# Performance work log

Measured on AMD Instinct MI355X. Metric: run time of the kernel, lower is better.

The kernel has to match this reference:

```python
"""Interleaved hybrid decoder trunk: 4 residual layers alternating two causal token mixers.

Layer i uses mixer (i mod 2): even layers run an S5-style complex-diagonal state-space
mixer, odd layers run MoBA-style block-sparse attention with learned block choice.
Each layer is: h <- h + OutProj( Mixer(InProj(RMSNorm(h))) * SiLU(gate) ), where the
single combined input projection yields the mixer's inputs and a SiLU gate path.

Input  x: (BATCH, SEQ, D_MODEL) float32
Output  : (BATCH, SEQ, D_MODEL) float32
"""
import jax, jax.numpy as jnp
from jax import lax
import numpy as np

D_MODEL = 1024
BATCH = 1
SEQ = 16384
DEPTH = 4

N_MIXERS = 2
N_SSM_LAYERS = (DEPTH + 1) // 2
N_ATTN_LAYERS = DEPTH // 2
SSM_WIDTH = D_MODEL
SSM_GROUP = 16
SSM_GROUPS = SSM_WIDTH // SSM_GROUP
SSM_STATE = 64
DT_MIN = 1e-3
DT_MAX = 1e-1
HEAD_DIM = 128
N_HEADS = D_MODEL // HEAD_DIM
ATTN_WIDTH = N_HEADS * HEAD_DIM
ROT_DIM = HEAD_DIM // 4
ROPE_THETA = 500000.0
MOBA_BLOCK = 256
MOBA_TOPK = 3
Q_CHUNK = 128
NORM_EPS = 1e-6


def rms_norm(x, g):
    xf = x.astype(jnp.float32)
    y = xf * lax.rsqrt(jnp.mean(xf * xf, axis=-1, keepdims=True) + NORM_EPS)
    return (y * g.astype(jnp.float32)).astype(x.dtype)


def partial_rotary(x, pos):
    half = ROT_DIM // 2
    inv_freq = ROPE_THETA ** (-(jnp.arange(half, dtype=jnp.float32) * 2.0) / ROT_DIM)
    ang = pos.astype(jnp.float32)[:, None] * inv_freq[None, :]
    cos, sin = jnp.cos(ang), jnp.sin(ang)
    xf = x.astype(jnp.float32)
    x1, x2, rest = xf[..., :half], xf[..., half:ROT_DIM], xf[..., ROT_DIM:]
    out = jnp.concatenate([x1 * cos - x2 * sin, x2 * cos + x1 * sin, rest], axis=-1)
    return out.astype(x.dtype)


def _complex_linear_combine(e1, e2):
    a1r, a1i, b1r, b1i = e1
    a2r, a2i, b2r, b2i = e2
    ar = a2r * a1r - a2i * a1i
    ai = a2r * a1i + a2i * a1r
    br = a2r * b1r - a2i * b1i + b2r
    bi = a2r * b1i + a2i * b1r + b2i
    return (ar, ai, br, bi)


def s5_mixer(h, w_in, a_re, a_im, log_dt, b_re, b_im, c_re, c_im, d_skip, w_glu, b_glu, w_out):
    bsz, seq, _ = h.shape
    proj = h @ w_in
    u, z = proj[..., :SSM_WIDTH], proj[..., SSM_WIDTH:]
    uf = u.astype(jnp.float32)
    ug = uf.reshape(bsz, seq, SSM_GROUPS, SSM_GROUP)
    dt = jnp.exp(log_dt.astype(jnp.float32))[:, None]
    lr, li = a_re.astype(jnp.float32), a_im.astype(jnp.float32)
    mag = jnp.exp(lr * dt)
    ab_re, ab_im = mag * jnp.cos(li * dt), mag * jnp.sin(li * dt)
    den = lr * lr + li * li
    nr, ni = ab_re - 1.0, ab_im
    f_re = (nr * lr + ni * li) / den
    f_im = (ni * lr - nr * li) / den
    bu_re = jnp.einsum('blgc,gpc->blgp', ug, b_re.astype(jnp.float32))
    bu_im = jnp.einsum('blgc,gpc->blgp', ug, b_im.astype(jnp.float32))
    in_re = f_re * bu_re - f_im * bu_im
    in_im = f_re * bu_im + f_im * bu_re
    a_re_t = jnp.broadcast_to(ab_re, in_re.shape)
    a_im_t = jnp.broadcast_to(ab_im, in_re.shape)
    _, _, s_re, s_im = lax.associative_scan(
        _complex_linear_combine, (a_re_t, a_im_t, in_re, in_im), axis=1)
    y = (jnp.einsum('blgp,gcp->blgc', s_re, c_re.astype(jnp.float32))
         - jnp.einsum('blgp,gcp->blgc', s_im, c_im.astype(jnp.float32)))
    y = y.reshape(bsz, seq, SSM_WIDTH) + d_skip.astype(jnp.float32) * uf
    y = jax.nn.gelu(y)
    y = y * jax.nn.sigmoid(y @ w_glu.astype(jnp.float32) + b_glu.astype(jnp.float32))
    y = y.astype(h.dtype) * jax.nn.silu(z)
    return y @ w_out


def moba_mixer(h, w_in, q_gain, k_gain, w_out):
    bsz, seq, _ = h.shape
    proj = h @ w_in
    q, k, v, z = jnp.split(proj, 4, axis=-1)

    def heads(t):
        return t.reshape(bsz, seq, N_HEADS, HEAD_DIM).transpose(0, 2, 1, 3)

    pos = jnp.arange(seq)
    q = partial_rotary(rms_norm(heads(q), q_gain), pos)
    k = partial_rotary(rms_norm(heads(k), k_gain), pos)
    v = heads(v)
    n_blocks = -(-seq // MOBA_BLOCK)
    pad = n_blocks * MOBA_BLOCK - seq
    k_pad = jnp.pad(k, ((0, 0), (0, 0), (0, pad), (0, 0)))
    v_pad = jnp.pad(v, ((0, 0), (0, 0), (0, pad), (0, 0)))
    k_blocks = k_pad.reshape(bsz, N_HEADS, n_blocks, MOBA_BLOCK, HEAD_DIM)
    v_blocks = v_pad.reshape(bsz, N_HEADS, n_blocks, MOBA_BLOCK, HEAD_DIM)
    k_mean = jnp.mean(k_blocks.astype(jnp.float32), axis=3)
    top_k = min(MOBA_TOPK, n_blocks)
    scale = HEAD_DIM ** -0.5
    b_idx = jnp.arange(bsz)[:, None, None, None]
    h_idx = jnp.arange(N_HEADS)[None, :, None, None]
    blk_ids = jnp.arange(n_blocks)
    key_off = jnp.arange(MOBA_BLOCK)

    def chunk(c):
        start = c * Q_CHUNK
        qc = lax.dynamic_slice_in_dim(q, start, Q_CHUNK, axis=2).astype(jnp.float32)
        own = start // MOBA_BLOCK
        q_pos = start + jnp.arange(Q_CHUNK)
        gate = jnp.einsum('bhqd,bhnd->bhqn', qc, k_mean)
        gate = jnp.where(blk_ids[None, None, None, :] < own, gate, -jnp.inf)
        _, sel = lax.top_k(gate, top_k)
        sel_valid = sel < own
        k_sel = k_blocks[b_idx, h_idx, sel].astype(jnp.float32)
        v_sel = v_blocks[b_idx, h_idx, sel].astype(jnp.float32)
        s_sel = jnp.einsum('bhqd,bhqnkd->bhqnk', qc, k_sel) * scale
        s_sel = jnp.where(sel_valid[..., None], s_sel, -jnp.inf)
        k_own = lax.dynamic_slice_in_dim(k_pad, own * MOBA_BLOCK, MOBA_BLOCK, axis=2).astype(jnp.float32)
        v_own = lax.dynamic_slice_in_dim(v_pad, own * MOBA_BLOCK, MOBA_BLOCK, axis=2).astype(jnp.float32)
        s_own = jnp.einsum('bhqd,bhkd->bhqk', qc, k_own) * scale
        causal = (own * MOBA_BLOCK + key_off)[None, :] <= q_pos[:, None]
        s_own = jnp.where(causal, s_own, -jnp.inf)
        logits = jnp.concatenate(
            [s_own, s_sel.reshape(bsz, N_HEADS, Q_CHUNK, top_k * MOBA_BLOCK)], axis=-1)
        p = jax.nn.softmax(logits, axis=-1)
        p_own = p[..., :MOBA_BLOCK]
        p_sel = p[..., MOBA_BLOCK:].reshape(bsz, N_HEADS, Q_CHUNK, top_k, MOBA_BLOCK)
        o = (jnp.einsum('bhqk,bhkd->bhqd', p_own, v_own)
             + jnp.einsum('bhqnk,bhqnkd->bhqd', p_sel, v_sel))
        return o.astype(h.dtype)

    out = lax.map(chunk, jnp.arange(seq // Q_CHUNK))
    out = out.transpose(1, 0, 3, 2, 4).reshape(bsz, seq, ATTN_WIDTH)
    return (out * jax.nn.silu(z)) @ w_out


def setup_inputs(seed: int = 0) -> dict:
    key = jax.random.key(seed)
    ks = jax.random.split(key, 20)
    f32 = jnp.float32
    na, nb = N_SSM_LAYERS, N_ATTN_LAYERS
    G, P, C = SSM_GROUPS, SSM_STATE, SSM_GROUP
    x = jax.random.normal(ks[0], (BATCH, SEQ, D_MODEL), f32)
    norm_g = 1.0 + 0.02 * jax.random.normal(ks[1], (DEPTH, D_MODEL), f32)
    ssm_w_in = jax.random.normal(ks[2], (na, D_MODEL, 2 * SSM_WIDTH), f32) * D_MODEL ** -0.5
    ssm_a_re = -0.5 + 0.01 * jax.random.normal(ks[3], (na, G, P), f32)
    ssm_a_im = (jnp.pi * jnp.arange(P, dtype=f32))[None, None, :] + 0.01 * jax.random.normal(ks[4], (na, G, P), f32)
    ssm_log_dt = jax.random.uniform(ks[5], (na, G), f32, minval=float(np.log(DT_MIN)), maxval=float(np.log(DT_MAX)))
    ssm_b_re = jax.random.normal(ks[6], (na, G, P, C), f32) * (2 * C) ** -0.5
    ssm_b_im = jax.random.normal(ks[7], (na, G, P, C), f32) * (2 * C) ** -0.5
    ssm_c_re = jax.random.normal(ks[8], (na, G, C, P), f32) * P ** -0.5
    ssm_c_im = jax.random.normal(ks[9], (na, G, C, P), f32) * P ** -0.5
    ssm_d = jax.random.normal(ks[10], (na, SSM_WIDTH), f32)
    ssm_w_glu = jax.random.normal(ks[11], (na, SSM_WIDTH, SSM_WIDTH), f32) * SSM_WIDTH ** -0.5
    ssm_b_glu = 0.01 * jax.random.normal(ks[12], (na, SSM_WIDTH), f32)
    ssm_w_out = jax.random.normal(ks[13], (na, SSM_WIDTH, D_MODEL), f32) * SSM_WIDTH ** -0.5
    attn_w_in = jax.random.normal(ks[14], (nb, D_MODEL, 4 * ATTN_WIDTH), f32) * D_MODEL ** -0.5
    attn_q_gain = 1.0 + 0.02 * jax.random.normal(ks[15], (nb, HEAD_DIM), f32)
    attn_k_gain = 1.0 + 0.02 * jax.random.normal(ks[16], (nb, HEAD_DIM), f32)
    attn_w_out = jax.random.normal(ks[17], (nb, ATTN_WIDTH, D_MODEL), f32) * ATTN_WIDTH ** -0.5
    return {"x": x, "norm_g": norm_g, "ssm_w_in": ssm_w_in, "ssm_a_re": ssm_a_re,
            "ssm_a_im": ssm_a_im, "ssm_log_dt": ssm_log_dt, "ssm_b_re": ssm_b_re,
            "ssm_b_im": ssm_b_im, "ssm_c_re": ssm_c_re, "ssm_c_im": ssm_c_im,
            "ssm_d": ssm_d, "ssm_w_glu": ssm_w_glu, "ssm_b_glu": ssm_b_glu,
            "ssm_w_out": ssm_w_out, "attn_w_in": attn_w_in, "attn_q_gain": attn_q_gain,
            "attn_k_gain": attn_k_gain, "attn_w_out": attn_w_out}


def reference(x, norm_g, ssm_w_in, ssm_a_re, ssm_a_im, ssm_log_dt, ssm_b_re, ssm_b_im,
              ssm_c_re, ssm_c_im, ssm_d, ssm_w_glu, ssm_b_glu, ssm_w_out,
              attn_w_in, attn_q_gain, attn_k_gain, attn_w_out):
    h = x
    for i in range(DEPTH):
        hn = rms_norm(h, norm_g[i])
        j = i // N_MIXERS
        if i % N_MIXERS == 0:
            y = s5_mixer(hn, ssm_w_in[j], ssm_a_re[j], ssm_a_im[j], ssm_log_dt[j],
                         ssm_b_re[j], ssm_b_im[j], ssm_c_re[j], ssm_c_im[j], ssm_d[j],
                         ssm_w_glu[j], ssm_b_glu[j], ssm_w_out[j])
        else:
            y = moba_mixer(hn, attn_w_in[j], attn_q_gain[j], attn_k_gain[j], attn_w_out[j])
        h = h + y
    return h
```

## Files before the change

kernel.hip:

```cpp
#include <hip/hip_runtime.h>
#include <hip/hip_cooperative_groups.h>
#include <cstdio>
#include <cstdint>
namespace cg = cooperative_groups;

#define LAS __attribute__((address_space(3)))
typedef unsigned short bf16_t;
typedef short bf16x8 __attribute__((ext_vector_type(8)));
typedef short s16x4 __attribute__((ext_vector_type(4)));
typedef float f32x2 __attribute__((ext_vector_type(2)));
typedef float f32x4 __attribute__((ext_vector_type(4)));
typedef float f32x16 __attribute__((ext_vector_type(16)));
typedef unsigned u32x2 __attribute__((ext_vector_type(2)));
typedef unsigned u32x4 __attribute__((ext_vector_type(4)));
typedef __bf16 bf16v2 __attribute__((ext_vector_type(2)));

__device__ __forceinline__ unsigned pk2(float lo, float hi) { f32x2 v = {lo, hi}; bf16v2 b = __builtin_convertvector(v, bf16v2); return __builtin_bit_cast(unsigned, b); }
__device__ __forceinline__ float bflo(unsigned w) { return __uint_as_float(w << 16); }
__device__ __forceinline__ float bfhi(unsigned w) { return __uint_as_float(w & 0xffff0000u); }
__device__ __forceinline__ float sigmoidf_(float x) { return 1.0f / (1.0f + __expf(-x)); }
__device__ __forceinline__ float gelu_tanh(float y) { const float t = 0.7978845608028654f * (y + 0.044715f * y * y * y); const float e = __expf(2.0f * t); const float th = 1.0f - 2.0f / (e + 1.0f); return 0.5f * y * (1.0f + th); }

__device__ __forceinline__ int tid_l() { int t = threadIdx.x; asm volatile("" : "+v"(t)); return t; }
__device__ __forceinline__ int sg_l(int v) { v = __builtin_amdgcn_readfirstlane(v); asm volatile("" : "+s"(v)); return v; }
constexpr int L = 16384, DM = 1024, NH = 8, HD = 128, NBLK = 64;
constexpr size_t MiB = 1u << 20;
constexpr size_t WS_CTL = 0, WS_BAR = 16 * 1024, WS_KMEAN = 256 * 1024, WS_ROWSQ = 512 * 1024;
constexpr int LDS_BARST = 146432;
constexpr size_t WS_W = 1 * MiB, WS_TAB = 11 * MiB, WS_XN = 21 * MiB, WS_BIG = 53 * MiB;
constexpr size_t WS_U = WS_BIG, WS_Z = WS_BIG + 32 * MiB, WS_YG = WS_BIG + 64 * MiB, WS_Y2 = WS_BIG + 96 * MiB;
constexpr size_t WS_P1 = 181 * MiB, WS_P2 = 213 * MiB, WS_SLOC = 181 * MiB, WS_SIN = 213 * MiB;
constexpr size_t WS_LPART = 245 * MiB, WS_ROPE = 247 * MiB, WS_EP = 249 * MiB, WS_END = 251 * MiB;
constexpr int EP_STRIDE = 19 * 64 * 2;
constexpr int TAB_STRIDE = 147456;
constexpr int LIST_PER_HEAD = 516096;
__host__ __device__ __forceinline__ int list_off(int n) { return 16128 * n - 128 * n * (n - 1); }
constexpr int LDS_BYTES = 147456;
constexpr float NORM_EPS = 1e-6f;

namespace pg8 {
constexpr int M_ROWS = 16384;
constexpr int BM = 256, BK = 64, HALF = 128, HTB = HALF * BK * 2, STAGE_BYTES = 8 * HTB, NXCD = 8, WGM = 8;
__host__ __device__ __forceinline__ int lds_byte(int r, int c) { const int st = (r >> 4) * 2 + (c >> 5), rr = r & 15, cc = c & 31, ob = rr * 64 + cc * 2; return st * 1024 + (ob ^ (((ob >> 9) & 1) << 5)); }
__host__ __device__ __forceinline__ void stage_rc(int b, int& R, int& C) { const int st = b / 1024, sb = b % 1024, swz = sb ^ (((sb >> 9) & 1) << 5); R = (st >> 1) * 16 + swz / 64; C = (st & 1) * 32 + (swz % 64) / 2; }
__host__ __device__ __forceinline__ int perm32(int rho) { const int n = rho >> 4, i = rho & 15; return 8 * (i >> 2) + 4 * n + (i & 3); }
struct Unit { int pm, pn; };
struct Gemm { const bf16_t* A; const bf16_t* Bt; int M, N, K; };
// ... 9 lines not shown
    __device__ __forceinline__ void a_ready(const Unit&) const {}
    __device__ __forceinline__ void done(const Unit&) const {}
};

struct EpiStore {
    static constexpr bool PERM = true, AFTER_DRAIN = false;
    bf16_t* O; int ldc; int split_cols; size_t split_stride; const float* rowsq; int ugm;
    __device__ __forceinline__ void operator()(const f32x4 (&acc)[2][2][4][2], const Unit& u, int wr, int wc, int fr, int fq) const {
        const int row0 = u.pm * BM + wr * 64 + fr; int colt = u.pn * BM; bf16_t* base = O;
        if (split_cols) { const int t = colt / split_cols; base += (size_t)t * split_stride; colt -= t * split_cols; }
        const int col0 = colt + wc * 32 + 8 * fq; const bool gm = ugm && base == O;
        float rsv[2][4];
#pragma unroll
        for (int ai = 0; ai < 2; ++ai)
#pragma unroll
            for (int m = 0; m < 4; ++m) rsv[ai][m] = rsqrtf(rowsq[row0 + ai * HALF + m * 16] * (1.f / 1024.f) + NORM_EPS);
        asm volatile("" ::: "memory");
#pragma unroll
        for (int ai = 0; ai < 2; ++ai)
#pragma unroll
            for (int m = 0; m < 4; ++m) { bf16_t* rowp = gm ? base + ((size_t)(col0 >> 4) * M_ROWS + (row0 + ai * HALF + m * 16)) * 16 + (col0 & 15) : base + (size_t)(row0 + ai * HALF + m * 16) * ldc + col0;
                const float rs = rsv[ai][m];
#pragma unroll
                for (int bj = 0; bj < 2; ++bj) { const f32x4 v0 = acc[ai][bj][m][0] * rs, v1 = acc[ai][bj][m][1] * rs;
                    u32x4 w; w.x = pk2(v0[0], v0[1]); w.y = pk2(v0[2], v0[3]); w.z = pk2(v1[0], v1[1]); w.w = pk2(v1[2], v1[3]);
                    *(u32x4*)(rowp + (gm ? (size_t)bj * 8 * M_ROWS * 16 : (size_t)bj * HALF)) = w; } }
    }
};
struct EpiGlu {
    static constexpr bool PERM = true, AFTER_DRAIN = false;
    const bf16_t* YG; const bf16_t* Z; const float* bias; bf16_t* O;
// ... 51 lines not shown
            asm volatile("" ::: "memory");
#pragma unroll
            for (int m = 0; m < 4; ++m) {
                float ss = 0.f;
#pragma unroll
                for (int bj = 0; bj < 2; ++bj) {
                    const size_t off = (size_t)(row0 + ai * HALF + m * 16) * DM + col0 + bj * HALF;
                    const f32x4 v0 = pre[m][bj][0] + acc[ai][bj][m][0], v1 = pre[m][bj][1] + acc[ai][bj][m][1];
                    *(f32x4*)(out + off) = v0; *(f32x4*)(out + off + 4) = v1;
                    if (xn) {
                        u32x4 w; w.x = pk2(v0[0], v0[1]); w.y = pk2(v0[2], v0[3]); w.z = pk2(v1[0], v1[1]); w.w = pk2(v1[2], v1[3]);
                        *(u32x4*)(xn + off) = w;
                        ss += (v0[0] * v0[0] + v0[1] * v0[1]) + (v0[2] * v0[2] + v0[3] * v0[3]) + (v1[0] * v1[0] + v1[1] * v1[1]) + (v1[2] * v1[2] + v1[3] * v1[3]);
                    }
                }
                if (xn) { ss += __shfl_xor(ss, 16); ss += __shfl_xor(ss, 32); if (fq == 0) atomicAdd(rowsq + row0 + ai * HALF + m * 16, ss); }
            }
        }
    }
};

template <class Epi, class Sched, bool ALIGN_EPI = false, bool SP2 = false, bool AGM = false>
__device__ __forceinline__ void gemm_phase(LAS unsigned char* lds, const Gemm g, const Sched& S, const Epi& E) {
    const int tid = tid_l(), wid = __builtin_amdgcn_readfirstlane(tid >> 6), lane = tid & 63, wr = wid >> 2, wc = wid & 3, fr = lane & 15, fq = lane >> 4;
    const int K = g.K, nt = K / BK;
    unsigned voffA[2], voffB[2];
#pragma unroll
    for (int i = 0; i < 2; ++i) { int R, C; stage_rc(tid * 16 + i * 8192, R, C); const int Rb = Epi::PERM ? ((R & ~31) + perm32(R & 31)) : R;
        voffA[i] = AGM ? (unsigned)(((C >> 4) * M_ROWS + R) * 16 + (C & 15)) * 2u : (unsigned)(R * K + C) * 2u; voffB[i] = (unsigned)(Rb * K + C) * 2u; }
    const size_t kstep = (size_t)(BK * 2);
    const size_t hstep = (size_t)HALF * K * 2;
// ... 222 lines not shown
    unsigned char* ws = a->ws;
    const int j = layer >> 1;
    if ((layer & 1) == 0) {
        for (int g = bid; g < 64; g += G) ssm_tables(a, j, g, smem, ws + WS_TAB + (size_t)g * TAB_STRIDE);
    }
    __syncthreads();
    float* scr = (float*)(smem + wave * 16384);
    const int gw = bid * 8 + wave, NGW = G * 8;
    bf16_t* Wb = (bf16_t*)(ws + WS_W);
    const float* gain = a->in[1] + layer * 1024;
    if ((layer & 1) == 0) {
        const float* w_in = a->in[2] + (size_t)j * 1024 * 2048; const float* w_glu = a->in[11] + (size_t)j * 1024 * 1024; const float* w_out = a->in[13] + (size_t)j * 1024 * 1024;
        for (int it = gw; it < 2048; it += NGW) {
            if (it < 1024) transpose_item<0, true>(w_in, 1024, 2048, Wb, scr, it, lane, gain);
            else if (it < 1536) transpose_item<0, false>(w_glu, 1024, 1024, Wb + 2048 * 1024, scr, it - 1024, lane);
            else transpose_item<0, false>(w_out, 1024, 1024, Wb + 3072 * 1024, scr, it - 1536, lane);
        }
    } else {
        const float* w_in = a->in[14] + (size_t)j * 1024 * 4096; const float* w_out = a->in[17] + (size_t)j * 1024 * 1024;
        for (int it = gw; it < 2560; it += NGW) {
            if (it < 2048) transpose_item<1, true>(w_in, 1024, 4096, Wb, scr, it, lane, gain);
            else transpose_item<2, false>(w_out, 1024, 1024, Wb + 4096 * 1024, scr, it - 2048, lane);
        }
    }
    if (layer == 0) {
        bf16_t* XN = (bf16_t*)(ws + WS_XN); float* rowsq = (float*)(ws + WS_ROWSQ);
        for (int m = gw; m < L; m += NGW) {
            const f32x4* xr = (const f32x4*)(h + (size_t)m * DM) + lane;
            f32x4 v[4]; float s = 0.f;
#pragma unroll
            for (int q = 0; q < 4; ++q) { v[q] = xr[64 * q]; s += (v[q].x * v[q].x + v[q].y * v[q].y) + (v[q].z * v[q].z + v[q].w * v[q].w); }
            s = wave_sum(s);
            if (lane == 0) rowsq[m] = s;
            u32x2* o8 = (u32x2*)(XN + (size_t)m * DM) + lane;
#pragma unroll
            for (int q = 0; q < 4; ++q) { u32x2 w; w.x = pk2(v[q].x, v[q].y); w.y = pk2(v[q].z, v[q].w); o8[64 * q] = w; }
        }
    }
}

__device__ __forceinline__ void ssm_s1(ArgsP a, unsigned char* smem) {
    const int tid = tid_l(), lane = tid & 63, wave = tid >> 6, G = sg_l(gridDim.x);
    unsigned char* ws = a->ws;
    const bf16_t* U = (const bf16_t*)(ws + WS_U); float* SL = (float*)(ws + WS_SLOC);
    { float* rowsq = (float*)(ws + WS_ROWSQ); for (int e = sg_l(blockIdx.x) * 512 + tid; e < L; e += G * 512) rowsq[e] = 0.f; }
    for (int unit = sg_l(blockIdx.x); unit < 256; unit += G) {
        const int g = unit >> 2, qtr = unit & 3;
        __syncthreads();
        { const u32x4* src = (const u32x4*)(ws + WS_TAB + (size_t)g * TAB_STRIDE + 16384); u32x4* dst = (u32x4*)smem; u32x4 tr[8];
#pragma unroll
          for (int i = 0; i < 8; ++i) tr[i] = src[tid + i * 512];
#pragma unroll
          for (int i = 0; i < 8; ++i) dst[tid + i * 512] = tr[i]; }
        __syncthreads();
#pragma unroll 1
        for (int nt = 0; nt < 2; ++nt) {
            const int chunk0 = qtr * 256 + wave * 32 + nt * 16, n = lane & 15;
            bf16x8 B[8];
#pragma unroll
            for (int ks = 0; ks < 8; ++ks) B[ks] = *(const bf16x8*)(U + ((size_t)g * L + (chunk0 + n) * 16 + ks * 2 + (lane >> 5)) * 16 + ((lane >> 4) & 1) * 8);
// ... 85 lines not shown
                *(u32x2*)(YG + off) = w;
                asm volatile("" ::: "memory");
            }
        }
    }
}

constexpr int QK_STRIDE = 4096;
constexpr int KL_STRIDE = 272, VL_STRIDE = 520, VT_OFF = 256 * KL_STRIDE;

__device__ __forceinline__ void attn_a1(ArgsP a, int j, unsigned char* smem, int dry) {
    const int tid = tid_l(), G = sg_l(gridDim.x);
    unsigned char* ws = a->ws;
    bf16_t* QKVZ = (bf16_t*)(ws + WS_BIG); const float* rope = (const float*)(ws + WS_ROPE); float* kmean = (float*)(ws + WS_KMEAN);
    if (sg_l(blockIdx.x) == 0) ((unsigned*)(ws + WS_CTL))[tid] = 0u;
    if (!dry) { float* rowsq = (float*)(ws + WS_ROWSQ); for (int e = sg_l(blockIdx.x) * 512 + tid; e < L; e += G * 512) rowsq[e] = 0.f; }
    const int seg = tid & 15, rg = tid >> 4;
    const float* qg = a->in[15] + j * 128 + seg * 8; const float* kg = a->in[16] + j * 128 + seg * 8;
    float gq[8], gk[8];
#pragma unroll
    for (int i = 0; i < 8; ++i) { gq[i] = qg[i]; gk[i] = kg[i]; }
    float* red = (float*)(smem + 72 * 1024);
    for (int unit = sg_l(blockIdx.x); unit < 512; unit += G) {
        const int h = unit & 7, b = unit >> 3;
        float ksum[8];
#pragma unroll
        for (int i = 0; i < 8; ++i) ksum[i] = 0.f;
        __syncthreads();
#pragma unroll 1
        for (int pb = 0; pb < 2; ++pb) {
            u32x4 rq[4], rk[4], rv[4]; f32x2 rp[4][8];
#pragma unroll
            for (int p4 = 0; p4 < 4; ++p4) {
                const int t = b * 256 + (pb * 4 + p4) * 32 + rg;
                const bf16_t* p = QKVZ + (size_t)t * QK_STRIDE + h * 128 + seg * 8;
                rq[p4] = *(const u32x4*)p; rk[p4] = *(const u32x4*)(p + 1024); rv[p4] = *(const u32x4*)(p + 2048);
// ... 131 lines not shown
    const int tid = tid_l();
    u32x4 kr[8], vr[8];
#pragma unroll
    for (int i = 0; i < 8; ++i) { const int e = tid + i * 512, key = e >> 4, pc = e & 15;
        kr[i] = *(const u32x4*)(QKVZ + (size_t)(n * 256 + key) * QK_STRIDE + 1024 + h * 128 + pc * 8); }
#pragma unroll
    for (int i = 0; i < 8; ++i) { const int e = tid + i * 512, d = e >> 5, pc = e & 31, key0 = pc * 8;
        vr[i] = *(const u32x4*)(QKVZ + (size_t)(n * 256 + 2 * d + (key0 >> 7)) * QK_STRIDE + 2048 + h * 128 + (key0 & 127)); }
#pragma unroll
    for (int i = 0; i < 8; ++i) { const int e = tid + i * 512, key = e >> 4, pc = e & 15; *(u32x4*)(smem + key * KL_STRIDE + pc * 16) = kr[i]; }
#pragma unroll
    for (int i = 0; i < 8; ++i) { const int e = tid + i * 512, d = e >> 5, pc = e & 31;
        u32x2* dst = (u32x2*)(smem + VT_OFF + d * VL_STRIDE + pc * 16);
        dst[0] = (u32x2){vr[i].x, vr[i].y}; dst[1] = (u32x2){vr[i].z, vr[i].w}; }
}
__device__ __forceinline__ void attn_core(const unsigned char* smem, const bf16x8 (&qf)[8], int nkt, int mask_kt, int qidx, float c1, float c2, f32x16 (&O)[4], float& lsum) {
    const int lane = tid_l() & 63, r = lane & 31, hh = lane >> 5;
    const unsigned char* kbase = smem + r * KL_STRIDE + hh * 16;
    const unsigned char* vbase = smem + VT_OFF + r * VL_STRIDE + hh * 8;
    bf16x8 Kf[8];
#pragma unroll
    for (int kk = 0; kk < 8; ++kk) Kf[kk] = *(const bf16x8*)(kbase + kk * 32);
    for (int kt = 0; kt < nkt; ++kt) {
        f32x16 S;
#pragma unroll
        for (int i = 0; i < 16; ++i) S[i] = 0.f;
#pragma unroll
        for (int kk = 0; kk < 8; ++kk) S = MFMA32(Kf[kk], qf[kk], S);
        s16x4 Vl[2][4], Vh[2][4];
#pragma unroll
        for (int s = 0; s < 2; ++s)
#pragma unroll
            for (int dt = 0; dt < 4; ++dt) { const unsigned char* vp = vbase + dt * 32 * VL_STRIDE + (kt * 32 + 16 * s) * 2; Vl[s][dt] = *(const s16x4*)vp; Vh[s][dt] = *(const s16x4*)(vp + 16); }
        { const int ktn = kt + 1 < nkt ? kt + 1 : kt;
#pragma unroll
          for (int kk = 0; kk < 8; ++kk) Kf[kk] = *(const bf16x8*)(kbase + ktn * 32 * KL_STRIDE + kk * 32); }
        asm volatile("" ::: "memory");
        float p[16];
#pragma unroll
        for (int i = 0; i < 16; ++i) { p[i] = __builtin_amdgcn_exp2f(S[i] * c1 - c2);
            if (kt == mask_kt) { const int key = kt * 32 + (i & 3) + 8 * (i >> 2) + 4 * hh; if (key > qidx) p[i] = 0.f; }
            lsum += p[i]; }
#pragma unroll
        for (int s = 0; s < 2; ++s) {
            u32x4 pw; pw.x = pk2(p[8 * s], p[8 * s + 1]); pw.y = pk2(p[8 * s + 2], p[8 * s + 3]); pw.z = pk2(p[8 * s + 4], p[8 * s + 5]); pw.w = pk2(p[8 * s + 6], p[8 * s + 7]);
            const bf16x8 pa = __builtin_bit_cast(bf16x8, pw);
#pragma unroll
            for (int dt = 0; dt < 4; ++dt) {
                const bf16x8 Bv = __builtin_shufflevector(Vl[s][dt], Vh[s][dt], 0, 1, 2, 3, 4, 5, 6, 7);
                O[dt] = MFMA32(pa, Bv, O[dt]);
            }
        }
    }
}
__device__ __forceinline__ float attn_ref(ArgsP a, int j) {
    const int lane = tid_l() & 63;
    float mq = fmaxf(fabsf(a->in[15][j * 128 + lane]), fabsf(a->in[15][j * 128 + 64 + lane]));
    float mk = fmaxf(fabsf(a->in[16][j * 128 + lane]), fabsf(a->in[16][j * 128 + 64 + lane]));
#pragma unroll
    for (int o = 1; o < 64; o <<= 1) { mq = fmaxf(mq, __shfl_xor(mq, o)); mk = fmaxf(mk, __shfl_xor(mk, o)); }
    return 11.313708499f * mq * mk;
}
constexpr int LDS_LQ = 141312;

__device__ __forceinline__ void attn_a3(ArgsP a, int j, unsigned char* smem) {
    const int tid = tid_l(), lane = tid & 63, wave = tid >> 6, G = sg_l(gridDim.x), r = lane & 31, hh = lane >> 5;
    unsigned char* ws = a->ws;
    const bf16_t* QKVZ = (const bf16_t*)(ws + WS_BIG);
    const unsigned* cnt = (const unsigned*)(ws + WS_CTL); const unsigned short* lists = (const unsigned short*)(ws + WS_TAB);
    float* lpart = (float*)(ws + WS_LPART);
    int* pre = (int*)(smem + 140 * 1024);
    const float ref = attn_ref(a, j), c1 = 0.08838834764831845f * 1.4426950408889634f, c2 = ref * 1.4426950408889634f;
    int* cntl = (int*)(smem + 136192);
    __syncthreads();
    { const int c = (int)cnt[tid]; cntl[tid] = c; pre[tid] = (c + 255) >> 8; }
    __syncthreads();
    for (int o = 1; o < 512; o <<= 1) { const int v = pre[tid] + (tid >= o ? pre[tid - o] : 0); __syncthreads(); pre[tid] = v; __syncthreads(); }
    const int total = pre[511]; const int bidx = sg_l(blockIdx.x);
    const int t_lo = (int)(((long)total * bidx) / G), t_hi = (int)(((long)total * (bidx + 1)) / G);
    int cur_pr = -1;
    int e_cur = -1; bf16x8 qf[8];
    auto tile_info = [&](int tile, int& pr, int& tl) { int lo = 0, hi = 511; while (lo < hi) { const int mid = (lo + hi) >> 1; if (pre[mid] > tile) hi = mid; else lo = mid + 1; } pr = lo; tl = tile - (pr ? pre[pr - 1] : 0); };
    auto load_entry = [&](int tile) -> int { int pr, tl; tile_info(tile, pr, tl); const int h = pr >> 6, n = pr & 63, c = cntl[pr]; const int li = tl * 256 + wave * 32 + r; const bool valid = li < c;
        const unsigned e = lists[(size_t)h * LIST_PER_HEAD + list_off(n) + (valid ? li : 0)]; return (int)e | (valid ? 0x10000 : 0); };
    int e_nxt = -1;
    if (t_lo < t_hi) { e_cur = load_entry(t_lo); if (t_lo + 1 < t_hi) e_nxt = load_entry(t_lo + 1); int pr, tl; tile_info(t_lo, pr, tl); const int h = pr >> 6;
#pragma unroll
        for (int kk = 0; kk < 8; ++kk) qf[kk] = *(const bf16x8*)(QKVZ + (size_t)(e_cur & 0x3fff) * QK_STRIDE + h * 128 + kk * 16 + hh * 8); }
    for (int tile = t_lo; tile < t_hi; ++tile) {
        int pr, tl; tile_info(tile, pr, tl);
        const int h = pr >> 6, n = pr & 63;
        if (pr != cur_pr) { __syncthreads(); load_kv(QKVZ, h, n, smem); __syncthreads(); cur_pr = pr; }
        int e_nn = -1; bf16x8 qn[8];
        if (tile + 2 < t_hi) e_nn = load_entry(tile + 2);
        if (tile + 1 < t_hi) { int pr2, tl2; tile_info(tile + 1, pr2, tl2); const int h2 = pr2 >> 6;
#pragma unroll
            for (int kk = 0; kk < 8; ++kk) qn[kk] = *(const bf16x8*)(QKVZ + (size_t)(e_nxt & 0x3fff) * QK_STRIDE + h2 * 128 + kk * 16 + hh * 8); }
        else {
#pragma unroll
            for (int kk = 0; kk < 8; ++kk) qn[kk] = qf[kk];
        }
        f32x16 O[4];
#pragma unroll
        for (int dt = 0; dt < 4; ++dt)
#pragma unroll
            for (int i = 0; i < 16; ++i) O[dt][i] = 0.f;
        float lsum = 0.f;
        attn_core(smem, qf, 8, -1, 0, c1, c2, O, lsum);
        lsum += __shfl_xor(lsum, 32);
        if (hh == 0 && (e_cur & 0x10000)) lpart[((size_t)((e_cur >> 14) & 3) * L + (e_cur & 0x3fff)) * 8 + h] = lsum;
#pragma unroll
        for (int i = 0; i < 16; ++i) {
            const int ei = __shfl(e_cur, (i & 3) + 8 * (i >> 2) + 4 * hh);
            if (ei & 0x10000) {
                const int slot = (ei >> 14) & 3, ti = ei & 0x3fff;
                bf16_t* P = (bf16_t*)(ws + (slot == 0 ? WS_XN : (slot == 1 ? WS_P1 : WS_P2))) + (size_t)ti * DM + h * 128 + r * 4;
                u32x2 w; w.x = pk2(O[0][i], O[1][i]); w.y = pk2(O[2][i], O[3][i]);
                *(u32x2*)P = w;
            }
        }
        e_cur = e_nxt; e_nxt = e_nn;
#pragma unroll
        for (int kk = 0; kk < 8; ++kk) qf[kk] = qn[kk];
    }
}
__device__ __forceinline__ void attn_a4(ArgsP a, int j, unsigned char* smem, int dry) {
    const int tid = tid_l(), lane = tid & 63, wave = tid >> 6, G = sg_l(gridDim.x), r = lane & 31, hh = lane >> 5;
    unsigned char* ws = a->ws;
    const bf16_t* QKVZ = (const bf16_t*)(ws + WS_BIG); const float* lpart = (const float*)(ws + WS_LPART);
    const float ref = attn_ref(a, j), c1 = 0.08838834764831845f * 1.4426950408889634f, c2 = ref * 1.4426950408889634f;
    float* lq = (float*)(smem + LDS_LQ) + wave * 32;
    const int qt = wave < 4 ? wave : 11 - wave;
    for (int unit = sg_l(blockIdx.x); unit < 512; unit += G) {
        const int h = unit & 7, b = unit >> 3;
        __syncthreads(); load_kv(QKVZ, h, b, smem); __syncthreads();
        const int qidx = qt * 32 + r, t = b * 256 + qidx;
        bf16x8 qf[8];
#pragma unroll
        for (int kk = 0; kk < 8; ++kk) qf[kk] = *(const bf16x8*)(QKVZ + (size_t)t * QK_STRIDE + h * 128 + kk * 16 + hh * 8);
        f32x16 O[4];
#pragma unroll
        for (int dt = 0; dt < 4; ++dt)
#pragma unroll
            for (int i = 0; i < 16; ++i) O[dt][i] = 0.f;
        float lsum = 0.f;
        attn_core(smem, qf, qt + 1, qt, qidx, c1, c2, O, lsum);
        lsum += __shfl_xor(lsum, 32);
        const int nsel = b < 3 ? b : 3;
        for (int s = 0; s < nsel; ++s) lsum += lpart[((size_t)s * L + t) * 8 + h];
        if (hh == 0) lq[r] = 1.0f / lsum;
        __builtin_amdgcn_wave_barrier(); asm volatile("s_waitcnt lgkmcnt(0)" ::: "memory");
#pragma unroll
        for (int ih = 0; ih < 2; ++ih) {
            u32x2 pv[8][3], zv[8];
#pragma unroll
            for (int i8 = 0; i8 < 8; ++i8) {
                const int i = ih * 8 + i8, qi = (i & 3) + 8 * (i >> 2) + 4 * hh; const size_t ti = (size_t)(b * 256 + qt * 32 + qi);
#pragma unroll
                for (int s = 0; s < 3; ++s) pv[i8][s] = s < nsel ? *(const u32x2*)((const bf16_t*)(ws + (s == 0 ? WS_XN : (s == 1 ? WS_P1 : WS_P2))) + ti * DM + h * 128 + r * 4) : (u32x2){0u, 0u};
                zv[i8] = *(const u32x2*)(QKVZ + ti * QK_STRIDE + 3072 + h * 128 + r * 4);
            }
// ... 88 lines not shown
__global__ void __launch_bounds__(512, 2) hybrid_fwd(Args a_unused) {
    extern __shared__ __attribute__((aligned(16))) unsigned char smem[];
    cg::grid_group grid = cg::this_grid();
    LAS unsigned char* lds = (LAS unsigned char*)smem;
    const ArgsP ap = (ArgsP)__builtin_amdgcn_kernarg_segment_ptr();
    if (threadIdx.x < 2) ((volatile LAS unsigned*)(lds + LDS_BARST))[threadIdx.x] = 0u;
    __syncthreads();
    if (blockIdx.x == 0) for (int e = threadIdx.x; e < XCD_BAR_WORDS; e += 512) ((unsigned*)(ap->ws + WS_BAR))[e] = 0u;

#define a launder(ap)
#define ws (launder(ap)->ws)
#define Wb ((bf16_t*)(ws + WS_W))
#define XN ((bf16_t*)(ws + WS_XN))
    REP(0) if (PH(0)) pre0_phase(a);
    grid.sync();
    const XcdBarrier xbar = xcd_barrier_post((unsigned*)(ws + WS_BAR), (volatile LAS unsigned*)(lds + LDS_BARST));
    for (int _x = 0; _x < XSYNC; ++_x) xcd_barrier(xbar);
    REP(0) if (PH(0)) prep_phase(a, 0, a->in[0], smem);
    xcd_barrier(xbar);
#pragma unroll 1
    for (int layer = 0; layer < 4; ++layer) {
        const int j = layer >> 1;
        if ((layer & 1) == 0) {
            REP(1) if (PH(1)) { pg8::Gemm g{layer == 0 ? XN : (bf16_t*)(ws + WS_Y2), Wb, L, 2048, 1024}; pg8::StaticOrder S; S.init(L, 2048, sg_l(gridDim.x), sg_l(blockIdx.x));
              pg8::EpiStore E{(bf16_t*)(ws + WS_U), 1024, 1024, (size_t)(WS_Z - WS_U) / 2, (const float*)(ws + WS_ROWSQ), 1};
              pg8::gemm_phase<pg8::EpiStore, pg8::StaticOrder, true, true>(lds, g, S, E); }
            xcd_barrier(xbar);
            REP(2) if (PH(2)) ssm_s1(a, smem);
            xcd_barrier(xbar);
            REP(3) if (PH(3)) ssm_s2(a, j, smem);
            xcd_barrier(xbar);
            REP(4) if (PH(4)) ssm_s3(a, j, smem);
            xcd_barrier(xbar);
            REP(5) if (PH(5)) { pg8::Gemm g{(const bf16_t*)(ws + WS_YG), Wb + 2048 * 1024, L, 1024, 1024}; pg8::StaticOrder S; S.init(L, 1024, sg_l(gridDim.x), sg_l(blockIdx.x));
              pg8::EpiGlu E{(const bf16_t*)(ws + WS_YG), (const bf16_t*)(ws + WS_Z), a->in[12] + j * 1024, (bf16_t*)(ws + WS_Y2)};
              pg8::gemm_phase<pg8::EpiGlu, pg8::StaticOrder, true, true, true>(lds, g, S, E); }
            xcd_barrier(xbar);
            REP(6) if (PH(6)) { pg8::Gemm g{(const bf16_t*)(ws + WS_Y2), Wb + 3072 * 1024, L, 1024, 1024}; pg8::StaticOrder S; S.init(L, 1024, sg_l(gridDim.x), sg_l(blockIdx.x));
              pg8::EpiRes E{layer == 0 ? a->in[0] : (const float*)a->out, a->out, layer < 3 ? XN : (bf16_t*)nullptr, (float*)(ws + WS_ROWSQ)};
              pg8::gemm_phase<pg8::EpiRes, pg8::StaticOrder, true, true>(lds, g, S, E); }
            xcd_barrier(xbar);
        } else {
            REP(7) if (PH(7)) { pg8::Gemm g{XN, Wb, L, 4096, 1024}; pg8::StaticOrder S; S.init(L, 4096, sg_l(gridDim.x), sg_l(blockIdx.x));
              pg8::EpiStore E{(bf16_t*)(ws + WS_BIG), 4096, 0, 0, (const float*)(ws + WS_ROWSQ), 0};
              pg8::gemm_phase<pg8::EpiStore, pg8::StaticOrder, true, true>(lds, g, S, E); }
            xcd_barrier(xbar);
            REP(8) if (PH(8)) attn_a1(a, j, smem, sg_l(_r == 0 && ((REP_MASK >> 8) & 1)));
            xcd_barrier(xbar);
            REP(9) if (PH(9)) attn_a2(a, smem, sg_l(_r == 0 && ((REP_MASK >> 9) & 1)));
            xcd_barrier(xbar);
            REP(10) if (PH(10)) attn_a3(a, j, smem);
            xcd_barrier(xbar);
            REP(11) if (PH(11)) attn_a4(a, j, smem, sg_l(_r == 0 && ((REP_MASK >> 11) & 1)));
            xcd_barrier(xbar);
            REP(12) if (PH(12)) { pg8::Gemm g{XN, Wb + 4096 * 1024, L, 1024, 1024}; pg8::StaticOrder S; S.init(L, 1024, sg_l(gridDim.x), sg_l(blockIdx.x));
              pg8::EpiRes E{(const float*)a->out, a->out, layer < 3 ? (bf16_t*)(ws + WS_Y2) : (bf16_t*)nullptr, (float*)(ws + WS_ROWSQ)};
              pg8::gemm_phase<pg8::EpiRes, pg8::StaticOrder, true, true>(lds, g, S, E); }
            xcd_barrier(xbar);
        }
        if (layer < 3) { REP(13) if (PH(13)) prep_phase(a, layer + 1, a->out, smem); xcd_barrier(xbar); }
    }
}

#undef a
#undef ws
#undef Wb
#undef XN
extern "C" void kernel_launch(void* const* d_in, const int* in_sizes, int n_in, void* d_out, int out_size, void* d_ws, size_t ws_size, hipStream_t stream) {
    static int grid = 0;
    if (grid == 0) {
        if (n_in != 18 || out_size != L * DM || ws_size < WS_END) { fprintf(stderr, "kernel_launch: unexpected shapes (n_in %d, out %d, ws %zu)\n", n_in, out_size, ws_size); grid = -1; return; }
        int dev = 0, cus = 0, per_cu = 0;
        (void)hipGetDevice(&dev); (void)hipDeviceGetAttribute(&cus, hipDeviceAttributeMultiprocessorCount, dev);
        (void)hipFuncSetAttribute((const void*)hybrid_fwd, hipFuncAttributeMaxDynamicSharedMemorySize, LDS_BYTES);
        (void)hipOccupancyMaxActiveBlocksPerMultiprocessor(&per_cu, (const void*)hybrid_fwd, 512, LDS_BYTES);
        if (per_cu < 1) { fprintf(stderr, "kernel_launch: occupancy query says %d blocks per CU\n", per_cu); per_cu = 1; }
        grid = cus * 1;
        if (grid > 256) grid = 256;
// ... 10 lines not shown
```

Before: 1.502 ms.

## Overlap next-layer weight prep with out-proj and drop row-sumsq atomics

```diff
diff --git a/kernel.hip b/kernel.hip
--- a/kernel.hip
+++ b/kernel.hip
@@ -25,12 +25,12 @@
 __device__ __forceinline__ int sg_l(int v) { v = __builtin_amdgcn_readfirstlane(v); asm volatile("" : "+s"(v)); return v; }
 constexpr int L = 16384, DM = 1024, NH = 8, HD = 128, NBLK = 64;
 constexpr size_t MiB = 1u << 20;
-constexpr size_t WS_CTL = 0, WS_BAR = 16 * 1024, WS_KMEAN = 256 * 1024, WS_ROWSQ = 512 * 1024;
+constexpr size_t WS_CTL = 0, WS_BAR = 16 * 1024, WS_KMEAN = 256 * 1024;
 constexpr int LDS_BARST = 146432;
 constexpr size_t WS_W = 1 * MiB, WS_TAB = 11 * MiB, WS_XN = 21 * MiB, WS_BIG = 53 * MiB;
 constexpr size_t WS_U = WS_BIG, WS_Z = WS_BIG + 32 * MiB, WS_YG = WS_BIG + 64 * MiB, WS_Y2 = WS_BIG + 96 * MiB;
 constexpr size_t WS_P1 = 181 * MiB, WS_P2 = 213 * MiB, WS_SLOC = 181 * MiB, WS_SIN = 213 * MiB;
-constexpr size_t WS_LPART = 245 * MiB, WS_ROPE = 247 * MiB, WS_EP = 249 * MiB, WS_END = 251 * MiB;
+constexpr size_t WS_LPART = 245 * MiB, WS_ROPE = 247 * MiB, WS_EP = 249 * MiB, WS_W2 = 251 * MiB, WS_ROWSQ = 253 * MiB, WS_END = 254 * MiB;
 constexpr int EP_STRIDE = 19 * 64 * 2;
 constexpr int TAB_STRIDE = 147456;
 constexpr int LIST_PER_HEAD = 516096;
@@ -70,7 +70,9 @@
 #pragma unroll
         for (int ai = 0; ai < 2; ++ai)
 #pragma unroll
-            for (int m = 0; m < 4; ++m) rsv[ai][m] = rsqrtf(rowsq[row0 + ai * HALF + m * 16] * (1.f / 1024.f) + NORM_EPS);
+            for (int m = 0; m < 4; ++m) { const f32x4* rp = (const f32x4*)(rowsq + (size_t)(row0 + ai * HALF + m * 16) * 16); const f32x4 q0 = rp[0], q1 = rp[1], q2 = rp[2], q3 = rp[3];
+                const float tot = (((q0[0] + q0[1]) + (q0[2] + q0[3])) + ((q1[0] + q1[1]) + (q1[2] + q1[3]))) + (((q2[0] + q2[1]) + (q2[2] + q2[3])) + ((q3[0] + q3[1]) + (q3[2] + q3[3])));
+                rsv[ai][m] = rsqrtf(tot * (1.f / 1024.f) + NORM_EPS); }
         asm volatile("" ::: "memory");
 #pragma unroll
         for (int ai = 0; ai < 2; ++ai)
@@ -152,7 +154,7 @@
                         ss += (v0[0] * v0[0] + v0[1] * v0[1]) + (v0[2] * v0[2] + v0[3] * v0[3]) + (v1[0] * v1[0] + v1[1] * v1[1]) + (v1[2] * v1[2] + v1[3] * v1[3]);
                     }
                 }
-                if (xn) { ss += __shfl_xor(ss, 16); ss += __shfl_xor(ss, 32); if (fq == 0) atomicAdd(rowsq + row0 + ai * HALF + m * 16, ss); }
+                if (xn) { ss += __shfl_xor(ss, 16); ss += __shfl_xor(ss, 32); if (fq == 0) rowsq[(size_t)(row0 + ai * HALF + m * 16) * 16 + u.pn * 4 + wc] = ss; }
             }
         }
     }
@@ -405,13 +407,13 @@
         for (int it = gw; it < 2048; it += NGW) {
             if (it < 1024) transpose_item<0, true>(w_in, 1024, 2048, Wb, scr, it, lane, gain);
             else if (it < 1536) transpose_item<0, false>(w_glu, 1024, 1024, Wb + 2048 * 1024, scr, it - 1024, lane);
-            else transpose_item<0, false>(w_out, 1024, 1024, Wb + 3072 * 1024, scr, it - 1536, lane);
+            else transpose_item<0, false>(w_out, 1024, 1024, Wb + 4096 * 1024, scr, it - 1536, lane);
         }
     } else {
         const float* w_in = a->in[14] + (size_t)j * 1024 * 4096; const float* w_out = a->in[17] + (size_t)j * 1024 * 1024;
         for (int it = gw; it < 2560; it += NGW) {
             if (it < 2048) transpose_item<1, true>(w_in, 1024, 4096, Wb, scr, it, lane, gain);
-            else transpose_item<2, false>(w_out, 1024, 1024, Wb + 4096 * 1024, scr, it - 2048, lane);
+            else transpose_item<2, false>(w_out, 1024, 1024, (bf16_t*)(ws + WS_W2), scr, it - 2048, lane);
         }
     }
     if (layer == 0) {
@@ -422,7 +424,7 @@
 #pragma unroll
             for (int q = 0; q < 4; ++q) { v[q] = xr[64 * q]; s += (v[q].x * v[q].x + v[q].y * v[q].y) + (v[q].z * v[q].z + v[q].w * v[q].w); }
             s = wave_sum(s);
-            if (lane == 0) rowsq[m] = s;
+            if (lane < 16) rowsq[(size_t)m * 16 + lane] = lane == 0 ? s : 0.f;
             u32x2* o8 = (u32x2*)(XN + (size_t)m * DM) + lane;
 #pragma unroll
             for (int q = 0; q < 4; ++q) { u32x2 w; w.x = pk2(v[q].x, v[q].y); w.y = pk2(v[q].z, v[q].w); o8[64 * q] = w; }
@@ -434,7 +436,6 @@
     const int tid = tid_l(), lane = tid & 63, wave = tid >> 6, G = sg_l(gridDim.x);
     unsigned char* ws = a->ws;
     const bf16_t* U = (const bf16_t*)(ws + WS_U); float* SL = (float*)(ws + WS_SLOC);
-    { float* rowsq = (float*)(ws + WS_ROWSQ); for (int e = sg_l(blockIdx.x) * 512 + tid; e < L; e += G * 512) rowsq[e] = 0.f; }
     for (int unit = sg_l(blockIdx.x); unit < 256; unit += G) {
         const int g = unit >> 2, qtr = unit & 3;
         __syncthreads();
@@ -550,12 +551,11 @@
     unsigned char* ws = a->ws;
     bf16_t* QKVZ = (bf16_t*)(ws + WS_BIG); const float* rope = (const float*)(ws + WS_ROPE); float* kmean = (float*)(ws + WS_KMEAN);
     if (sg_l(blockIdx.x) == 0) ((unsigned*)(ws + WS_CTL))[tid] = 0u;
-    if (!dry) { float* rowsq = (float*)(ws + WS_ROWSQ); for (int e = sg_l(blockIdx.x) * 512 + tid; e < L; e += G * 512) rowsq[e] = 0.f; }
     const int seg = tid & 15, rg = tid >> 4;
     const float* qg = a->in[15] + j * 128 + seg * 8; const float* kg = a->in[16] + j * 128 + seg * 8;
     float gq[8], gk[8];
 #pragma unroll
-    for (int i = 0; i < 8; ++i) { gq[i] = qg[i]; gk[i] = kg[i]; }
+    for (int i = 0; i < 8; ++i) { gq[i] = qg[i] * (0.08838834764831845f * 1.4426950408889634f); gk[i] = kg[i]; }
     float* red = (float*)(smem + 72 * 1024);
     for (int unit = sg_l(blockIdx.x); unit < 512; unit += G) {
         const int h = unit & 7, b = unit >> 3;
@@ -717,43 +717,56 @@
         u32x2* dst = (u32x2*)(smem + VT_OFF + d * VL_STRIDE + pc * 16);
         dst[0] = (u32x2){vr[i].x, vr[i].y}; dst[1] = (u32x2){vr[i].z, vr[i].w}; }
 }
-__device__ __forceinline__ void attn_core(const unsigned char* smem, const bf16x8 (&qf)[8], int nkt, int mask_kt, int qidx, float c1, float c2, f32x16 (&O)[4], float& lsum) {
+__device__ __forceinline__ void attn_core(const unsigned char* smem, const bf16x8 (&qf)[8], int nkt, int mask_kt, int qidx, float c2, f32x16 (&O)[4], float& lsum) {
     const int lane = tid_l() & 63, r = lane & 31, hh = lane >> 5;
     const unsigned char* kbase = smem + r * KL_STRIDE + hh * 16;
     const unsigned char* vbase = smem + VT_OFF + r * VL_STRIDE + hh * 8;
     bf16x8 Kf[8];
 #pragma unroll
     for (int kk = 0; kk < 8; ++kk) Kf[kk] = *(const bf16x8*)(kbase + kk * 32);
+    f32x16 Sc;
+#pragma unroll
+    for (int i = 0; i < 16; ++i) Sc[i] = -c2;
+#pragma unroll
+    for (int kk = 0; kk < 8; ++kk) Sc = MFMA32(Kf[kk], qf[kk], Sc);
+    if (nkt > 1) {
+#pragma unroll
+        for (int kk = 0; kk < 8; ++kk) Kf[kk] = *(const bf16x8*)(kbase + 32 * KL_STRIDE + kk * 32);
+    }
+#pragma unroll 1
     for (int kt = 0; kt < nkt; ++kt) {
-        f32x16 S;
-#pragma unroll
-        for (int i = 0; i < 16; ++i) S[i] = 0.f;
-#pragma unroll
-        for (int kk = 0; kk < 8; ++kk) S = MFMA32(Kf[kk], qf[kk], S);
-        s16x4 Vl[2][4], Vh[2][4];
-#pragma unroll
-        for (int s = 0; s < 2; ++s)
-#pragma unroll
-            for (int dt = 0; dt < 4; ++dt) { const unsigned char* vp = vbase + dt * 32 * VL_STRIDE + (kt * 32 + 16 * s) * 2; Vl[s][dt] = *(const s16x4*)vp; Vh[s][dt] = *(const s16x4*)(vp + 16); }
-        { const int ktn = kt + 1 < nkt ? kt + 1 : kt;
-#pragma unroll
-          for (int kk = 0; kk < 8; ++kk) Kf[kk] = *(const bf16x8*)(kbase + ktn * 32 * KL_STRIDE + kk * 32); }
+        s16x4 V0l[4], V0h[4];
+#pragma unroll
+        for (int dt = 0; dt < 4; ++dt) { const unsigned char* vp = vbase + dt * 32 * VL_STRIDE + (kt * 32) * 2; V0l[dt] = *(const s16x4*)vp; V0h[dt] = *(const s16x4*)(vp + 16); }
+        f32x16 Sn;
+#pragma unroll
+        for (int i = 0; i < 16; ++i) Sn[i] = -c2;
+        if (kt + 1 < nkt) {
+#pragma unroll
+            for (int kk = 0; kk < 8; ++kk) Sn = MFMA32(Kf[kk], qf[kk], Sn);
+            const int kt2 = kt + 2 < nkt ? kt + 2 : kt + 1;
+#pragma unroll
+            for (int kk = 0; kk < 8; ++kk) Kf[kk] = *(const bf16x8*)(kbase + kt2 * 32 * KL_STRIDE + kk * 32);
+        }
         asm volatile("" ::: "memory");
         float p[16];
 #pragma unroll
-        for (int i = 0; i < 16; ++i) { p[i] = __builtin_amdgcn_exp2f(S[i] * c1 - c2);
+        for (int i = 0; i < 16; ++i) { p[i] = __builtin_amdgcn_exp2f(Sc[i]);
             if (kt == mask_kt) { const int key = kt * 32 + (i & 3) + 8 * (i >> 2) + 4 * hh; if (key > qidx) p[i] = 0.f; }
             lsum += p[i]; }
-#pragma unroll
-        for (int s = 0; s < 2; ++s) {
-            u32x4 pw; pw.x = pk2(p[8 * s], p[8 * s + 1]); pw.y = pk2(p[8 * s + 2], p[8 * s + 3]); pw.z = pk2(p[8 * s + 4], p[8 * s + 5]); pw.w = pk2(p[8 * s + 6], p[8 * s + 7]);
-            const bf16x8 pa = __builtin_bit_cast(bf16x8, pw);
-#pragma unroll
-            for (int dt = 0; dt < 4; ++dt) {
-                const bf16x8 Bv = __builtin_shufflevector(Vl[s][dt], Vh[s][dt], 0, 1, 2, 3, 4, 5, 6, 7);
-                O[dt] = MFMA32(pa, Bv, O[dt]);
-            }
-        }
+        u32x4 pw0; pw0.x = pk2(p[0], p[1]); pw0.y = pk2(p[2], p[3]); pw0.z = pk2(p[4], p[5]); pw0.w = pk2(p[6], p[7]);
+        u32x4 pw1; pw1.x = pk2(p[8], p[9]); pw1.y = pk2(p[10], p[11]); pw1.z = pk2(p[12], p[13]); pw1.w = pk2(p[14], p[15]);
+        asm volatile("" ::: "memory");
+        s16x4 V1l[4], V1h[4];
+#pragma unroll
+        for (int dt = 0; dt < 4; ++dt) { const unsigned char* vp = vbase + dt * 32 * VL_STRIDE + (kt * 32 + 16) * 2; V1l[dt] = *(const s16x4*)vp; V1h[dt] = *(const s16x4*)(vp + 16); }
+        { const bf16x8 pa = __builtin_bit_cast(bf16x8, pw0);
+#pragma unroll
+          for (int dt = 0; dt < 4; ++dt) O[dt] = MFMA32(pa, __builtin_shufflevector(V0l[dt], V0h[dt], 0, 1, 2, 3, 4, 5, 6, 7), O[dt]); }
+        { const bf16x8 pa = __builtin_bit_cast(bf16x8, pw1);
+#pragma unroll
+          for (int dt = 0; dt < 4; ++dt) O[dt] = MFMA32(pa, __builtin_shufflevector(V1l[dt], V1h[dt], 0, 1, 2, 3, 4, 5, 6, 7), O[dt]); }
+        Sc = Sn;
     }
 }
 __device__ __forceinline__ float attn_ref(ArgsP a, int j) {
@@ -773,7 +786,7 @@
     const unsigned* cnt = (const unsigned*)(ws + WS_CTL); const unsigned short* lists = (const unsigned short*)(ws + WS_TAB);
     float* lpart = (float*)(ws + WS_LPART);
     int* pre = (int*)(smem + 140 * 1024);
-    const float ref = attn_ref(a, j), c1 = 0.08838834764831845f * 1.4426950408889634f, c2 = ref * 1.4426950408889634f;
+    const float ref = attn_ref(a, j), c2 = ref * 1.4426950408889634f;
     int* cntl = (int*)(smem + 136192);
     __syncthreads();
     { const int c = (int)cnt[tid]; cntl[tid] = c; pre[tid] = (c + 255) >> 8; }
@@ -794,22 +807,18 @@
         int pr, tl; tile_info(tile, pr, tl);
         const int h = pr >> 6, n = pr & 63;
         if (pr != cur_pr) { __syncthreads(); load_kv(QKVZ, h, n, smem); __syncthreads(); cur_pr = pr; }
-        int e_nn = -1; bf16x8 qn[8];
+        int e_nn = -1;
         if (tile + 2 < t_hi) e_nn = load_entry(tile + 2);
-        if (tile + 1 < t_hi) { int pr2, tl2; tile_info(tile + 1, pr2, tl2); const int h2 = pr2 >> 6;
-#pragma unroll
-            for (int kk = 0; kk < 8; ++kk) qn[kk] = *(const bf16x8*)(QKVZ + (size_t)(e_nxt & 0x3fff) * QK_STRIDE + h2 * 128 + kk * 16 + hh * 8); }
-        else {
-#pragma unroll
-            for (int kk = 0; kk < 8; ++kk) qn[kk] = qf[kk];
-        }
         f32x16 O[4];
 #pragma unroll
         for (int dt = 0; dt < 4; ++dt)
 #pragma unroll
             for (int i = 0; i < 16; ++i) O[dt][i] = 0.f;
         float lsum = 0.f;
-        attn_core(smem, qf, 8, -1, 0, c1, c2, O, lsum);
+        attn_core(smem, qf, 8, -1, 0, c2, O, lsum);
+        if (tile + 1 < t_hi) { int pr2, tl2; tile_info(tile + 1, pr2, tl2); const int h2 = pr2 >> 6;
+#pragma unroll
+            for (int kk = 0; kk < 8; ++kk) qf[kk] = *(const bf16x8*)(QKVZ + (size_t)(e_nxt & 0x3fff) * QK_STRIDE + h2 * 128 + kk * 16 + hh * 8); }
         lsum += __shfl_xor(lsum, 32);
         if (hh == 0 && (e_cur & 0x10000)) lpart[((size_t)((e_cur >> 14) & 3) * L + (e_cur & 0x3fff)) * 8 + h] = lsum;
 #pragma unroll
@@ -823,15 +832,13 @@
             }
         }
         e_cur = e_nxt; e_nxt = e_nn;
-#pragma unroll
-        for (int kk = 0; kk < 8; ++kk) qf[kk] = qn[kk];
     }
 }
 __device__ __forceinline__ void attn_a4(ArgsP a, int j, unsigned char* smem, int dry) {
     const int tid = tid_l(), lane = tid & 63, wave = tid >> 6, G = sg_l(gridDim.x), r = lane & 31, hh = lane >> 5;
     unsigned char* ws = a->ws;
     const bf16_t* QKVZ = (const bf16_t*)(ws + WS_BIG); const float* lpart = (const float*)(ws + WS_LPART);
-    const float ref = attn_ref(a, j), c1 = 0.08838834764831845f * 1.4426950408889634f, c2 = ref * 1.4426950408889634f;
+    const float ref = attn_ref(a, j), c2 = ref * 1.4426950408889634f;
     float* lq = (float*)(smem + LDS_LQ) + wave * 32;
     const int qt = wave < 4 ? wave : 11 - wave;
     for (int unit = sg_l(blockIdx.x); unit < 512; unit += G) {
@@ -847,7 +854,7 @@
 #pragma unroll
             for (int i = 0; i < 16; ++i) O[dt][i] = 0.f;
         float lsum = 0.f;
-        attn_core(smem, qf, qt + 1, qt, qidx, c1, c2, O, lsum);
+        attn_core(smem, qf, qt + 1, qt, qidx, c2, O, lsum);
         lsum += __shfl_xor(lsum, 32);
         const int nsel = b < 3 ? b : 3;
         for (int s = 0; s < nsel; ++s) lsum += lpart[((size_t)s * L + t) * 8 + h];
@@ -966,10 +973,11 @@
 #define XN ((bf16_t*)(ws + WS_XN))
     REP(0) if (PH(0)) pre0_phase(a);
     grid.sync();
-    const XcdBarrier xbar = xcd_barrier_post((unsigned*)(ws + WS_BAR), (volatile LAS unsigned*)(lds + LDS_BARST));
-    for (int _x = 0; _x < XSYNC; ++_x) xcd_barrier(xbar);
+    (void)xcd_barrier_post((unsigned*)(ws + WS_BAR), (volatile LAS unsigned*)(lds + LDS_BARST));
+#define GSYNC() do { XcdBarrier _b; _b.bar = (unsigned*)(ws + WS_BAR); _b.x = xb_xcc_id(); _b.st = (volatile LAS unsigned*)(lds + LDS_BARST); xcd_barrier(_b); } while (0)
+    for (int _x = 0; _x < XSYNC; ++_x) GSYNC();
     REP(0) if (PH(0)) prep_phase(a, 0, a->in[0], smem);
-    xcd_barrier(xbar);
+    GSYNC();
 #pragma unroll 1
     for (int layer = 0; layer < 4; ++layer) {
         const int j = layer >> 1;
@@ -977,43 +985,45 @@
             REP(1) if (PH(1)) { pg8::Gemm g{layer == 0 ? XN : (bf16_t*)(ws + WS_Y2), Wb, L, 2048, 1024}; pg8::StaticOrder S; S.init(L, 2048, sg_l(gridDim.x), sg_l(blockIdx.x));
               pg8::EpiStore E{(bf16_t*)(ws + WS_U), 1024, 1024, (size_t)(WS_Z - WS_U) / 2, (const float*)(ws + WS_ROWSQ), 1};
               pg8::gemm_phase<pg8::EpiStore, pg8::StaticOrder, true, true>(lds, g, S, E); }
-            xcd_barrier(xbar);
+            GSYNC();
             REP(2) if (PH(2)) ssm_s1(a, smem);
-            xcd_barrier(xbar);
+            GSYNC();
             REP(3) if (PH(3)) ssm_s2(a, j, smem);
-            xcd_barrier(xbar);
+            GSYNC();
             REP(4) if (PH(4)) ssm_s3(a, j, smem);
-            xcd_barrier(xbar);
+            GSYNC();
             REP(5) if (PH(5)) { pg8::Gemm g{(const bf16_t*)(ws + WS_YG), Wb + 2048 * 1024, L, 1024, 1024}; pg8::StaticOrder S; S.init(L, 1024, sg_l(gridDim.x), sg_l(blockIdx.x));
               pg8::EpiGlu E{(const bf16_t*)(ws + WS_YG), (const bf16_t*)(ws + WS_Z), a->in[12] + j * 1024, (bf16_t*)(ws + WS_Y2)};
               pg8::gemm_phase<pg8::EpiGlu, pg8::StaticOrder, true, true, true>(lds, g, S, E); }
-            xcd_barrier(xbar);
-            REP(6) if (PH(6)) { pg8::Gemm g{(const bf16_t*)(ws + WS_Y2), Wb + 3072 * 1024, L, 1024, 1024}; pg8::StaticOrder S; S.init(L, 1024, sg_l(gridDim.x), sg_l(blockIdx.x));
+            GSYNC();
+            if (layer < 3) { if (PH(13)) prep_phase(a, layer + 1, a->out, smem); __syncthreads(); }
+            REP(6) if (PH(6)) { pg8::Gemm g{(const bf16_t*)(ws + WS_Y2), Wb + 4096 * 1024, L, 1024, 1024}; pg8::StaticOrder S; S.init(L, 1024, sg_l(gridDim.x), sg_l(blockIdx.x));
               pg8::EpiRes E{layer == 0 ? a->in[0] : (const float*)a->out, a->out, layer < 3 ? XN : (bf16_t*)nullptr, (float*)(ws + WS_ROWSQ)};
               pg8::gemm_phase<pg8::EpiRes, pg8::StaticOrder, true, true>(lds, g, S, E); }
-            xcd_barrier(xbar);
+            GSYNC();
         } else {
             REP(7) if (PH(7)) { pg8::Gemm g{XN, Wb, L, 4096, 1024}; pg8::StaticOrder S; S.init(L, 4096, sg_l(gridDim.x), sg_l(blockIdx.x));
               pg8::EpiStore E{(bf16_t*)(ws + WS_BIG), 4096, 0, 0, (const float*)(ws + WS_ROWSQ), 0};
               pg8::gemm_phase<pg8::EpiStore, pg8::StaticOrder, true, true>(lds, g, S, E); }
-            xcd_barrier(xbar);
+            GSYNC();
             REP(8) if (PH(8)) attn_a1(a, j, smem, sg_l(_r == 0 && ((REP_MASK >> 8) & 1)));
-            xcd_barrier(xbar);
+            GSYNC();
             REP(9) if (PH(9)) attn_a2(a, smem, sg_l(_r == 0 && ((REP_MASK >> 9) & 1)));
-            xcd_barrier(xbar);
+            GSYNC();
             REP(10) if (PH(10)) attn_a3(a, j, smem);
-            xcd_barrier(xbar);
+            GSYNC();
             REP(11) if (PH(11)) attn_a4(a, j, smem, sg_l(_r == 0 && ((REP_MASK >> 11) & 1)));
-            xcd_barrier(xbar);
-            REP(12) if (PH(12)) { pg8::Gemm g{XN, Wb + 4096 * 1024, L, 1024, 1024}; pg8::StaticOrder S; S.init(L, 1024, sg_l(gridDim.x), sg_l(blockIdx.x));
+            GSYNC();
+            if (layer < 3) { if (PH(13)) prep_phase(a, layer + 1, a->out, smem); __syncthreads(); }
+            REP(12) if (PH(12)) { pg8::Gemm g{XN, (const bf16_t*)(ws + WS_W2), L, 1024, 1024}; pg8::StaticOrder S; S.init(L, 1024, sg_l(gridDim.x), sg_l(blockIdx.x));
               pg8::EpiRes E{(const float*)a->out, a->out, layer < 3 ? (bf16_t*)(ws + WS_Y2) : (bf16_t*)nullptr, (float*)(ws + WS_ROWSQ)};
               pg8::gemm_phase<pg8::EpiRes, pg8::StaticOrder, true, true>(lds, g, S, E); }
-            xcd_barrier(xbar);
-        }
-        if (layer < 3) { REP(13) if (PH(13)) prep_phase(a, layer + 1, a->out, smem); xcd_barrier(xbar); }
-    }
-}
-
+            GSYNC();
+        }
+    }
+}
+
+#undef GSYNC
 #undef a
 #undef ws
 #undef Wb
```

Result: faster. 1.469 ms (-2.2%).
